# Optimization experiments

Measured on AMD Instinct MI355X. Metric: run time of the kernel, lower is better.

The kernel has to match this reference:

```python
import math
import jax, jax.numpy as jnp
from jax import lax
import numpy as np

D_MODEL = 1024
BATCH = 4
SEQ = 4096
DEPTH = 2

HEAD_DIM = 64
SSM_HEADS = 16
SSM_HEAD_DIM = HEAD_DIM
SSM_D_INNER = SSM_HEADS * SSM_HEAD_DIM
SSM_GROUPS = 2
SSM_HEADS_PER_GROUP = SSM_HEADS // SSM_GROUPS
SSM_STATE = 128
SSM_CONV = 4
SSM_CHUNK = 128
SSM_CONV_DIM = SSM_D_INNER + 2 * SSM_GROUPS * SSM_STATE
SB_HEADS = 8
SB_WIDTH = SB_HEADS * HEAD_DIM
DIFF_HEADS = 4
DIFF_QK_DIM = HEAD_DIM
DIFF_V_DIM = 2 * HEAD_DIM
DIFF_QK_WIDTH = DIFF_HEADS * 2 * DIFF_QK_DIM
DIFF_WIDTH = DIFF_HEADS * DIFF_V_DIM
MIX_WIDTH = SSM_D_INNER + SB_WIDTH + DIFF_WIDTH
IN_SPLITS = (SSM_D_INNER, SSM_CONV_DIM, SSM_HEADS,
             SB_WIDTH, SB_WIDTH, SB_WIDTH,
             DIFF_QK_WIDTH, DIFF_QK_WIDTH, DIFF_WIDTH)
IN_DIM = sum(IN_SPLITS)
D_FF = 2816
FFN_HALF = 0.5
N_REL_BUCKETS = 32
REL_MAX_DIST = 128
Q_BLOCK = 128
N_MOD = 9
EPS = 1e-6


def _rmsnorm(x, g):
    xf = x.astype(jnp.float32)
    y = xf * lax.rsqrt(jnp.mean(xf * xf, axis=-1, keepdims=True) + EPS)
    return (y * g.astype(jnp.float32)).astype(x.dtype)


def _modulate(h, shift, scale):
    return h * (1 + scale[:, None, :]) + shift[:, None, :]


def _swiglu(h, w13, w2):
    a, u = jnp.split(h @ w13, 2, axis=-1)
    return (jax.nn.silu(a) * u) @ w2


def _causal_depthwise_conv(u, w, b):
    k = w.shape[-1]
    rhs = jnp.transpose(w)[:, None, :].astype(u.dtype)
    out = lax.conv_general_dilated(u, rhs, window_strides=(1,), padding=[(k - 1, 0)],
                                   dimension_numbers=("NWC", "WIO", "NWC"),
                                   feature_group_count=u.shape[-1])
    return out + b.astype(u.dtype)


def _t5_bucket(dist):
    max_exact = N_REL_BUCKETS // 2
    d = jnp.maximum(dist.astype(jnp.float32), float(max_exact))
    large = max_exact + (jnp.log(d / max_exact) / math.log(REL_MAX_DIST / max_exact)
                         * (N_REL_BUCKETS - max_exact)).astype(jnp.int32)
    large = jnp.minimum(large, N_REL_BUCKETS - 1)
    return jnp.where(dist < max_exact, dist, large)


def _sweep_query_blocks(fn, seq):
    starts = jnp.arange(seq // Q_BLOCK, dtype=jnp.int32) * Q_BLOCK
    out = lax.map(fn, starts)
    nb, b, qb = out.shape[:3]
    return jnp.moveaxis(out, 0, 1).reshape((b, nb * qb) + out.shape[3:])


def _ssd_mixer(z, xbc, dt_raw, conv_w, conv_b, dt_bias, a_log, d_skip, norm_g):
    f32 = jnp.float32
    b, s, _ = z.shape
    nc = s // SSM_CHUNK
    xbc = jax.nn.silu(_causal_depthwise_conv(xbc, conv_w, conv_b))
    xs, bm, cm = jnp.split(xbc, [SSM_D_INNER, SSM_D_INNER + SSM_GROUPS * SSM_STATE], axis=-1)
    dt = jax.nn.softplus(dt_raw.astype(f32) + dt_bias.astype(f32))
    a = -jnp.exp(a_log.astype(f32))
    xh = xs.astype(f32).reshape(b, s, SSM_HEADS, SSM_HEAD_DIM)
    xd = (xh * dt[..., None]).reshape(b, nc, SSM_CHUNK, SSM_GROUPS, SSM_HEADS_PER_GROUP, SSM_HEAD_DIM)
    bc = bm.astype(f32).reshape(b, nc, SSM_CHUNK, SSM_GROUPS, SSM_STATE)
    cc = cm.astype(f32).reshape(b, nc, SSM_CHUNK, SSM_GROUPS, SSM_STATE)
    da = (dt * a).reshape(b, nc, SSM_CHUNK, SSM_GROUPS, SSM_HEADS_PER_GROUP)
    da = jnp.transpose(da, (0, 3, 4, 1, 2))
    a_cum = jnp.cumsum(da, axis=-1)
    causal = jnp.tril(jnp.ones((SSM_CHUNK, SSM_CHUNK), dtype=bool))
    seg = a_cum[..., :, None] - a_cum[..., None, :]
    decay = jnp.exp(jnp.where(causal, seg, -jnp.inf))
    cb = jnp.einsum("bclgn,bcsgn->bgcls", cc, bc)
    y_diag = jnp.einsum("bgecls,bcsgep->bclgep", cb[:, :, None] * decay, xd)
    decay_to_end = jnp.exp(a_cum[..., -1:] - a_cum)
    chunk_states = jnp.einsum("bclgn,bgecl,bclgep->bcgepn", bc, decay_to_end, xd)
    chunk_decay = jnp.exp(a_cum[..., -1])

    def carry_state(h, inp):
        st, dec = inp
        return h * dec[..., None, None] + st, h

    h0 = jnp.zeros_like(chunk_states[:, 0])
    _, prev = lax.scan(carry_state, h0,
                       (jnp.moveaxis(chunk_states, 1, 0), jnp.moveaxis(chunk_decay, -1, 0)))
    prev = jnp.moveaxis(prev, 0, 1)
    y_off = jnp.einsum("bclgn,bcgepn,bgecl->bclgep", cc, prev, jnp.exp(a_cum))
    y = (y_diag + y_off).reshape(b, s, SSM_HEADS, SSM_HEAD_DIM) + d_skip.astype(f32)[:, None] * xh
    y = y.reshape(b, s, SSM_D_INNER) * jax.nn.silu(z.astype(f32))
    yg = y.reshape(b, s, SSM_GROUPS, SSM_D_INNER // SSM_GROUPS)
    yg = yg * lax.rsqrt(jnp.mean(yg * yg, axis=-1, keepdims=True) + EPS)
    return (yg.reshape(b, s, SSM_D_INNER) * norm_g.astype(f32)).astype(z.dtype)


def _stick_breaking_attention(q, k, v):
    b, s, h, d = q.shape
    scale = d ** -0.5
    kpos = jnp.arange(s, dtype=jnp.int32)

    def block(start):
        qb = lax.dynamic_slice_in_dim(q, start, Q_BLOCK, axis=1)
        qpos = start + jnp.arange(Q_BLOCK, dtype=jnp.int32)
        strict = kpos[None, :] < qpos[:, None]
        logits = jnp.einsum("bqhd,bkhd->bhqk", qb, k).astype(jnp.float32) * scale
        log_1m_beta = jnp.where(strict, jax.nn.log_sigmoid(-logits), 0.0)
        log_stick = lax.cumsum(log_1m_beta, axis=3, reverse=True) - log_1m_beta
        weights = jnp.where(strict, jnp.exp(jax.nn.log_sigmoid(logits) + log_stick), 0.0)
        return jnp.einsum("bhqk,bkhd->bqhd", weights.astype(v.dtype), v)

    return _sweep_query_blocks(block, s).reshape(b, s, h * d)


def _diff_attention(q, k, v, rel_bias, lam, lambda_init, subln_g):
    b, s, h, _, dk = q.shape
    scale = dk ** -0.5
    kpos = jnp.arange(s, dtype=jnp.int32)

    def block(start):
        qb = lax.dynamic_slice_in_dim(q, start, Q_BLOCK, axis=1)
        qpos = start + jnp.arange(Q_BLOCK, dtype=jnp.int32)
        causal = kpos[None, :] <= qpos[:, None]
        bucket = _t5_bucket(jnp.maximum(qpos[:, None] - kpos[None, :], 0))
        bias = jnp.transpose(rel_bias[bucket], (2, 0, 1)).astype(jnp.float32)
        logits = jnp.einsum("bqhmd,bkhmd->bmhqk", qb, k).astype(jnp.float32) * scale + bias
        p = jax.nn.softmax(jnp.where(causal, logits, -jnp.inf), axis=-1)
        attn = p[:, 0] - lam * p[:, 1]
        return jnp.einsum("bhqk,bkhe->bqhe", attn.astype(v.dtype), v)

    o = _sweep_query_blocks(block, s)
    o = _rmsnorm(o, subln_g) * (1.0 - lambda_init)
    return o.reshape(b, s, h * DIFF_V_DIM)


def _hybrid_mixer(h, w_in, conv_w, conv_b, dt_bias, a_log, d_skip, ssm_norm,
                  lq1, lk1, lq2, lk2, subln_g, rel_bias, w_out, lambda_init):
    b, s, _ = h.shape
    offsets = [int(o) for o in np.cumsum(IN_SPLITS)[:-1]]
    z, xbc, dt_raw, sq, sk, sv, dq, dkk, dv = jnp.split(h @ w_in, offsets, axis=-1)
    y_ssm = _ssd_mixer(z, xbc, dt_raw, conv_w, conv_b, dt_bias, a_log, d_skip, ssm_norm)
    y_sb = _stick_breaking_attention(sq.reshape(b, s, SB_HEADS, HEAD_DIM),
                                     sk.reshape(b, s, SB_HEADS, HEAD_DIM),
                                     sv.reshape(b, s, SB_HEADS, HEAD_DIM))
    lam = (jnp.exp(jnp.sum(lq1.astype(jnp.float32) * lk1.astype(jnp.float32)))
           - jnp.exp(jnp.sum(lq2.astype(jnp.float32) * lk2.astype(jnp.float32))) + lambda_init)
    y_diff = _diff_attention(dq.reshape(b, s, DIFF_HEADS, 2, DIFF_QK_DIM),
                             dkk.reshape(b, s, DIFF_HEADS, 2, DIFF_QK_DIM),
                             dv.reshape(b, s, DIFF_HEADS, DIFF_V_DIM),
                             rel_bias, lam, lambda_init, subln_g)
    y = jnp.concatenate([y_ssm.astype(h.dtype), y_sb.astype(h.dtype), y_diff.astype(h.dtype)], axis=-1)
    return y @ w_out


def setup_inputs(seed: int = 0) -> dict:
    key = jax.random.key(seed)
    ks = jax.random.split(key, 32)
    f32 = jnp.float32

    def nrm(k, shape, scale):
        return jax.random.normal(k, shape, f32) * scale

    def gain(k, shape):
        return 1.0 + 0.01 * jax.random.normal(k, shape, f32)

    gate_rows = jnp.zeros((N_MOD, D_MODEL), f32).at[2::3].set(1.0).reshape(-1)
    dt = jnp.exp(jax.random.uniform(ks[9], (DEPTH, SSM_HEADS), f32)
                 * (math.log(0.1) - math.log(0.001)) + math.log(0.001))
    dt = jnp.maximum(dt, 1e-4)
    return {
        "x": jax.random.normal(ks[0], (BATCH, SEQ, D_MODEL), f32),
        "c": jax.random.normal(ks[1], (BATCH, D_MODEL), f32),
        "ada_w": nrm(ks[2], (DEPTH, D_MODEL, N_MOD * D_MODEL), 0.1 * D_MODEL ** -0.5),
        "ada_b": 0.01 * jax.random.normal(ks[3], (DEPTH, N_MOD * D_MODEL), f32) + gate_rows,
        "ffn1_norm": gain(ks[4], (DEPTH, D_MODEL)),
        "ffn1_w13": nrm(ks[5], (DEPTH, D_MODEL, 2 * D_FF), D_MODEL ** -0.5),
        "ffn1_w2": nrm(ks[6], (DEPTH, D_FF, D_MODEL), D_FF ** -0.5),
        "mix_norm": gain(ks[7], (DEPTH, D_MODEL)),
        "w_in": nrm(ks[8], (DEPTH, D_MODEL, IN_DIM), D_MODEL ** -0.5),
        "ssm_conv_w": nrm(ks[10], (DEPTH, SSM_CONV_DIM, SSM_CONV), SSM_CONV ** -0.5),
        "ssm_conv_b": nrm(ks[11], (DEPTH, SSM_CONV_DIM), 0.01),
        "ssm_dt_bias": dt + jnp.log(-jnp.expm1(-dt)),
        "ssm_a_log": jnp.log(jax.random.uniform(ks[12], (DEPTH, SSM_HEADS), f32, 1.0, 16.0)),
        "ssm_d": gain(ks[13], (DEPTH, SSM_HEADS)),
        "ssm_norm": gain(ks[14], (DEPTH, SSM_D_INNER)),
        "diff_lambda_q1": nrm(ks[15], (DEPTH, DIFF_QK_DIM), 0.1),
        "diff_lambda_k1": nrm(ks[16], (DEPTH, DIFF_QK_DIM), 0.1),
        "diff_lambda_q2": nrm(ks[17], (DEPTH, DIFF_QK_DIM), 0.1),
        "diff_lambda_k2": nrm(ks[18], (DEPTH, DIFF_QK_DIM), 0.1),
        "diff_subln": gain(ks[19], (DEPTH, DIFF_V_DIM)),
        "rel_bias": nrm(ks[20], (N_REL_BUCKETS, DIFF_HEADS), 0.5),
        "w_out": nrm(ks[21], (DEPTH, MIX_WIDTH, D_MODEL), MIX_WIDTH ** -0.5),
        "ffn2_norm": gain(ks[22], (DEPTH, D_MODEL)),
        "ffn2_w13": nrm(ks[23], (DEPTH, D_MODEL, 2 * D_FF), D_MODEL ** -0.5),
        "ffn2_w2": nrm(ks[24], (DEPTH, D_FF, D_MODEL), D_FF ** -0.5),
        "final_norm": gain(ks[25], (D_MODEL,)),
    }


def reference(x, c, ada_w, ada_b, ffn1_norm, ffn1_w13, ffn1_w2, mix_norm, w_in,
              ssm_conv_w, ssm_conv_b, ssm_dt_bias, ssm_a_log, ssm_d, ssm_norm,
              diff_lambda_q1, diff_lambda_k1, diff_lambda_q2, diff_lambda_k2, diff_subln,
              rel_bias, w_out, ffn2_norm, ffn2_w13, ffn2_w2, final_norm):
    b = x.shape[0]
    cond = jax.nn.silu(c)
    for l in range(DEPTH):
        mod = (cond @ ada_w[l] + ada_b[l]).reshape(b, N_MOD, D_MODEL)
        h = _modulate(_rmsnorm(x, ffn1_norm[l]), mod[:, 0], mod[:, 1])
        x = x + FFN_HALF * mod[:, 2][:, None, :] * _swiglu(h, ffn1_w13[l], ffn1_w2[l])
        lambda_init = 0.8 - 0.6 * math.exp(-0.3 * l)
        h = _modulate(_rmsnorm(x, mix_norm[l]), mod[:, 3], mod[:, 4])
# ... rest of the reference not shown
```

## Files before the change

### kernel.hip

```cpp
#include <hip/hip_runtime.h>
#include <cstdio>
#include <cstdint>
#include <cmath>

#define DEV __device__ __forceinline__
#define LAS __attribute__((address_space(3)))
typedef unsigned short bf16_t;
typedef unsigned u32x4 __attribute__((ext_vector_type(4)));
typedef unsigned u32x2 __attribute__((ext_vector_type(2)));
typedef float f32x4 __attribute__((ext_vector_type(4)));

constexpr int D = 1024, NB = 4, S = 4096, M = NB * S, NL = 2, DFF = 2816, MODW = 9 * D;
constexpr int PW = 5632, NIN = 5888;
constexpr int PZ = 0, PSQ = 1024, PDQ = 1536, PSK = 2048, PSV = 2560, PDK = 3072, PDV = 3584, PXBC = 4096;
constexpr int PXS = PXBC, PBM = PXBC + 1024, PCM = PXBC + 1280;
constexpr int CH = 128, NCHUNK = S / CH, GCH = NB * NCHUNK;
constexpr float EPS = 1e-6f;
constexpr int NTHREADS = 512, NWAVES = 8;

constexpr size_t KiB = 1024, MiB = 1024 * 1024;
constexpr size_t WS_BAR = 0;
constexpr size_t WS_MOD = 64 * KiB;
constexpr size_t WS_ROWSS = 352 * KiB;
constexpr size_t WS_CD = 480 * KiB;
// ... 392 lines not shown
    if constexpr (!ALIGN_EPI) { if (wr == 0) PG8_BAR; }
    PG8_BAR;
    if constexpr (Epi::AFTER_DRAIN) { E.fused(acc, cur, wr, wc, fr, fq, lds, wid, lane); S.done(cur); }
#undef PG8_SA
#undef PG8_SB
#undef PG8_STAGE
#undef PG8_LDA
#undef PG8_LDB
#undef PG8_MMA
#undef PG8_WAIT_V
#undef PG8_WAIT_L
#undef PG8_BAR
#undef PG8_SCHED
}
}
DEV void ph_conv(const Params& p, int l, int tid) {
    bf16_t* P = (bf16_t*)(p.ws + WS_P); const bf16_t* HALO = (const bf16_t*)(p.ws + WS_HALO);
    const float* cw = p.in[I_CW] + (size_t)l * 1536 * 4; const float* cb = p.in[I_CB] + (size_t)l * 1536;
    for (int task = BIDX * NTHREADS + tid; task < GCH * 768; task += GDIM * NTHREADS) {
        const int gc = task / 768, ch = (task % 768) * 2; const int r0 = gc * CH;
        const f32x4 w0 = *(const f32x4*)(cw + ch * 4), w1 = *(const f32x4*)(cw + ch * 4 + 4); const float b0 = cb[ch], b1 = cb[ch + 1];
        float a3 = 0.f, a2 = 0.f, a1 = 0.f, c3 = 0.f, c2 = 0.f, c1 = 0.f;
        if (gc % NCHUNK != 0) { const bf16_t* hp = HALO + (size_t)gc * 3 * 1536 + ch;
            const unsigned h0 = *(const unsigned*)(hp), h1 = *(const unsigned*)(hp + 1536), h2 = *(const unsigned*)(hp + 2 * 1536);
            a3 = bflo(h0); c3 = bfhi(h0); a2 = bflo(h1); c2 = bfhi(h1); a1 = bflo(h2); c1 = bfhi(h2); }
        unsigned* col = (unsigned*)(P + (size_t)r0 * PW + PXBC + ch);
        for (int i = 0; i < CH; ++i) {
            const unsigned raw = col[(size_t)i * (PW / 2)]; const float a0 = bflo(raw), c0 = bfhi(raw);
            const float ya = b0 + w0.x * a3 + w0.y * a2 + w0.z * a1 + w0.w * a0, yc = b1 + w1.x * c3 + w1.y * c2 + w1.z * c1 + w1.w * c0;
            col[(size_t)i * (PW / 2)] = pk2(siluf(ya), siluf(yc));
            a3 = a2; a2 = a1; a1 = a0; c3 = c2; c2 = c1; c1 = c0;
        }
    }
}

DEV void ssd_head_scalars(const Params& p, int l, int r0, int h, LAS float* s_dt, LAS float* s_ac, int tid, int wave, int lane) {
    const float* DT = (const float*)(p.ws + WS_DT);
    if (tid < CH) { const float dtv = softplusf(DT[(size_t)(r0 + tid) * 16 + h] + p.in[I_DTB][l * 16 + h]); s_dt[tid] = dtv; s_ac[tid] = dtv * (-__expf(p.in[I_ALOG][l * 16 + h])); }
    __syncthreads();
    if (wave == 0) { const float v0 = s_ac[2 * lane], v1 = s_ac[2 * lane + 1]; const float s = v0 + v1; const float inc = wave_incl_scan(s, lane); s_ac[2 * lane] = inc - s + v0; s_ac[2 * lane + 1] = inc; }
    __syncthreads();
}
DEV void ph_ssd_state(const Params& p, int l, LAS unsigned char* lds, int tid, int wave, int lane) {
    LAS bf16_t* Bs = (LAS bf16_t*)lds;
    LAS float* xdd = (LAS float*)(lds + 34816);
    LAS float* s_dt = (LAS float*)(lds + 34816 + 32768);
// ... 11 lines not shown
          for (int q = 0; q < 2; ++q) { const u32x4 v = *(const u32x4*)(src + q * 8); LAS float* d = xdd + row * 64 + p0 + q * 8;
              d[0] = bflo(v.x) * f; d[1] = bfhi(v.x) * f; d[2] = bflo(v.y) * f; d[3] = bfhi(v.y) * f; d[4] = bflo(v.z) * f; d[5] = bfhi(v.z) * f; d[6] = bflo(v.w) * f; d[7] = bfhi(v.w) * f; } }
        __syncthreads();
        const int pp = tid >> 3, ng = tid & 7; float acc[16];
#pragma unroll
        for (int j = 0; j < 16; ++j) acc[j] = 0.f;
        for (int ll = 0; ll < CH; ++ll) { const float xv = xdd[ll * 64 + pp]; const u32x4 b0 = *(const LAS u32x4*)(Bs + ll * 136 + ng * 16), b1 = *(const LAS u32x4*)(Bs + ll * 136 + ng * 16 + 8);
            acc[0] += xv * bflo(b0.x); acc[1] += xv * bfhi(b0.x); acc[2] += xv * bflo(b0.y); acc[3] += xv * bfhi(b0.y); acc[4] += xv * bflo(b0.z); acc[5] += xv * bfhi(b0.z); acc[6] += xv * bflo(b0.w); acc[7] += xv * bfhi(b0.w);
            acc[8] += xv * bflo(b1.x); acc[9] += xv * bfhi(b1.x); acc[10] += xv * bflo(b1.y); acc[11] += xv * bfhi(b1.y); acc[12] += xv * bflo(b1.z); acc[13] += xv * bfhi(b1.z); acc[14] += xv * bflo(b1.w); acc[15] += xv * bfhi(b1.w); }
        float* dst = ST + (((size_t)gc * 16 + h) * 64 + pp) * 128 + ng * 16;
#pragma unroll
        for (int q = 0; q < 4; ++q) *(f32x4*)(dst + q * 4) = (f32x4){acc[q * 4], acc[q * 4 + 1], acc[q * 4 + 2], acc[q * 4 + 3]};
        if (tid == 0) CD[gc * 16 + h] = __expf(s_ac[127]);
    }
}
DEV void ph_ssd_scan(const Params& p, int tid) {
    float* ST = (float*)(p.ws + WS_ST); const float* CD = (const float*)(p.ws + WS_CD);
    for (int e = BIDX * NTHREADS + tid; e < NB * 16 * 64 * 128; e += GDIM * NTHREADS) {
        const int b = e >> 17, h = (e >> 13) & 15, pn = e & 8191; float hc = 0.f;
        for (int c = 0; c < NCHUNK; ++c) { const int gc = b * NCHUNK + c; const size_t idx = ((size_t)gc * 16 + h) * 8192 + pn; const float t = ST[idx]; ST[idx] = hc; hc = hc * CD[gc * 16 + h] + t; }
    }
}
DEV void ph_ssd_out(const Params& p, int l, LAS unsigned char* lds, int tid, int wave, int lane) {
    LAS bf16_t* Cs = (LAS bf16_t*)lds;
    LAS bf16_t* Bs = (LAS bf16_t*)(lds + 34816);
    LAS float* prev = (LAS float*)(lds + 34816);
    LAS bf16_t* CBs = (LAS bf16_t*)(lds + 2 * 34816);
    LAS float* xd = (LAS float*)(lds + 3 * 34816);
    LAS float* s_dt = (LAS float*)(lds + 4 * 34816); LAS float* s_ac = s_dt + 128; LAS float* s_ss = s_dt + 256;
    bf16_t* P = (bf16_t*)(p.ws + WS_P); const float* ST = (const float*)(p.ws + WS_ST); float* ROWSS = (float*)(p.ws + WS_ROWSS);
    for (int unit = BIDX; unit < GCH * 2; unit += GDIM) {
        const int gc = unit >> 1, g = unit & 1, r0 = gc * CH;
        __syncthreads();
        { const int row = tid >> 2, c0 = (tid & 3) * 32; const bf16_t* sc = P + (size_t)(r0 + row) * PW + PCM + g * 128 + c0; const bf16_t* sb = P + (size_t)(r0 + row) * PW + PBM + g * 128 + c0;
#pragma unroll
// ... 352 lines not shown
    asm volatile("s_waitcnt lgkmcnt(0)":::"memory");
    #pragma unroll
    for(int i=0;i<4;++i){const int row=i*8+(lane_e>>3),ch=lane_e&7; const u32x4 v=*(const u32x4*)(stg+row*64+ch*8); ATTN_STORE16(Ow+(long)row*OPITCH+ch*8,v);} }
  asm volatile("s_waitcnt lgkmcnt(0)\n\ts_barrier":::"memory");
  #undef DMA_K
  #undef DMA_V
  #undef CMASK
  #undef BIASQ
  #undef BIASADD
  #undef START
  #undef RESC
  #undef ROT
}
constexpr int ATTN_LDS_BYTES=LDS_BYTES;
constexpr int SB_KB=0, SB_VB=16384, SB_FLG=32768, SB_OST=33024, SB_LDS=SB_OST+NW*4096;
__device__ __forceinline__ void sb_unit(int b,int qb,bf16*Qp,const bf16*__restrict__ Kp,const bf16*__restrict__ Vp,char*shm,const int tid){
  const int lane=tid&63,r32=lane&31,hi=lane>>5; const int wid=__builtin_amdgcn_readfirstlane(tid>>6);
  const long rowbase=(long)b*SEQ; const int q0=qb*QB;
  bf16*Qw=Qp+(rowbase+q0+wid*QBLK)*DM;
  bf16x8 qr[4];
  #pragma unroll
  for(int d0=0;d0<4;++d0)qr[d0]=*reinterpret_cast<const bf16x8*>(&Qw[(long)r32*DM+d0*16+hi*8]);
  bf16x8 UA,UB,ONES;
  #pragma unroll
  for(int j=0;j<8;++j){ const int kvp=8*(j>>2)+4*hi+(j&3); UA[j]=(kvp>r32)?(short)0x3F80:(short)0; UB[j]=(kvp+16>r32)?(short)0x3F80:(short)0; ONES[j]=(short)0x3F80; }
  float z0_=0.f;asm volatile("":"+v"(z0_));
  f32x16 o[2]; float R=z0_;
  #pragma unroll
  for(int r=0;r<16;++r){o[0][r]=z0_;o[1][r]=z0_;}
  const int qw0=q0+wid*QBLK, qabs=qw0+r32;
  const int NT=(q0+QB)/KVBLK;
// ... 52 lines not shown
    __syncthreads();
    int alld=1;
    #pragma unroll
    for(int w=0;w<NW;++w)alld&=flg[w];
    if(alld||kt==0)break;
    --kt;cur^=1;
  }
  { int lane_e=lane; asm volatile("":"+v"(lane_e)); const int r32e=lane_e&31,hie=lane_e>>5;
    bf16*stg=(bf16*)(shm+SB_OST)+wid*2048;
    #pragma unroll
    for(int r=0;r<16;++r){const int orow=crow(r,hie);
      #pragma unroll
      for(int d0=0;d0<2;++d0)stg[orow*64+d0*32+r32e]=__float2bfloat16(o[d0][r]);}
    asm volatile("s_waitcnt lgkmcnt(0)":::"memory");
    #pragma unroll
    for(int i=0;i<4;++i){const int row=i*8+(lane_e>>3),ch=lane_e&7; const u32x4 v=*(const u32x4*)(stg+row*64+ch*8); *(u32x4*)(Qw+(long)row*DM+ch*8)=v;} }
  __syncthreads();
}
__device__ __forceinline__ void sb_attn_phase(char*lds,bf16*P,int vcu,int G,const int tid){
  #pragma unroll 1
  for(int u=vcu;u<512;u+=G){ int u_=u; asm volatile("":"+s"(u_)); int tid_=tid; asm volatile("":"+v"(tid_));
    const int qb=u_&15,bh=u_>>4,h=bh&7,b=bh>>3;
    sb_unit(b,qb,P+1024+h*64,P+2048+h*64,P+2560+h*64,lds,tid_); }
}
constexpr int SO_C=0, SO_CBT=32768, SO_XD=73728, SO_SC=139264, SO_END=SO_SC+4096;
__device__ __forceinline__ bf16x8 vfrag(lds_cptr vb,int i){ const s16x4 lo=vtr(vb+((i>>2)*4096+(i&3)*1024)), hh=vtr(vb+((i>>2)*4096+(i&3)*1024+512)); return (bf16x8){lo[0],lo[1],lo[2],lo[3],hh[0],hh[1],hh[2],hh[3]}; }
__device__ __forceinline__ float bfl(unsigned w){return __uint_as_float(w<<16);} __device__ __forceinline__ float bfh(unsigned w){return __uint_as_float(w&0xffff0000u);}
__device__ __forceinline__ float lane_get_f(float v,int src){ return __int_as_float(__builtin_amdgcn_ds_bpermute(src<<2,__float_as_int(v))); }
__device__ __forceinline__ void ssd_scalars(__attribute__((address_space(3))) float*sc,const float*DT,int r0,int h,float dtb,float alog,int lane){
  const float a2=-__expf(alog)*1.4426950408889634f;
  float d0=DT[(size_t)(r0+2*lane)*16+h]+dtb, d1=DT[(size_t)(r0+2*lane+1)*16+h]+dtb;
  d0=__builtin_fmaxf(d0,0.f)+__logf(1.f+__expf(-__builtin_fabsf(d0))); d1=__builtin_fmaxf(d1,0.f)+__logf(1.f+__expf(-__builtin_fabsf(d1)));
  const float v0=d0*a2,v1=d1*a2; float s=v0+v1;
  #pragma unroll
  for(int o=1;o<64;o<<=1){ const float t=lane_get_f(s,lane-o); if(lane>=o)s+=t; }
  sc[2*lane]=s-v1; sc[2*lane+1]=s; sc[128+2*lane]=d0; sc[128+2*lane+1]=d1;
  asm volatile("s_waitcnt lgkmcnt(0)":::"memory");
}
__device__ __forceinline__ void ssd_out_unit(int gc,int g,bf16*P,const float*ST,const float*DT,const float*dtb,const float*alog,const float*dsk,char*shm,const int tid){
  const int lane=tid&63,r32=lane&31,hi=lane>>5; const int wid=__builtin_amdgcn_readfirstlane(tid>>6); const int e=wid>>1,pr=wid&1;
  const int r0=gc*128; const lds_cptr s3=(lds_cptr)shm;
  typedef __attribute__((address_space(3))) u32x4* lds_u4p; typedef __attribute__((address_space(3))) float* lds_fp;
  #define MF(a,b,c) __builtin_amdgcn_mfma_f32_32x32x16_bf16(a,b,c,0,0,0)
  #pragma unroll
  for(int i=0;i<4;++i){ const int q=tid+512*i,row=q&127,ch=q>>7; *(lds_u4p)(s3+SO_C+ch*2048+row*16)=*(const u32x4*)(P+(size_t)(r0+row)*DM+5376+g*128+ch*8); }
  __syncthreads();
  for(int blk=wid;blk<10;blk+=8){ const int lb=(blk<1)?0:(blk<3)?1:(blk<6)?2:3, sb=blk-lb*(lb+1)/2; f32x16 acc={};
    const bf16*bp=P+(size_t)(r0+32*sb+r32)*DM+5120+g*128+8*hi;
    #pragma unroll
    for(int ks=0;ks<8;++ks){ const bf16x8 a=*reinterpret_cast<const bf16x8*>(bp+16*ks); const bf16x8 b=*(const __attribute__((address_space(3))) bf16x8*)(s3+SO_C+(2*ks+hi)*2048+(32*lb+r32)*16); acc=MF(a,b,acc); }
    #pragma unroll
    for(int r=0;r<16;++r)*(lds_fp)(s3+SO_CBT+blk*4096+r*256+lane*4)=acc[r]; }
  #pragma unroll 1
  for(int rd=0;rd<2;++rd){
    __syncthreads();
    const int h=8*g+4*rd+e;
    const lds_fp sc=(lds_fp)(s3+SO_SC+e*1024);
    ssd_scalars(sc,DT,r0,h,dtb[h],alog[h],lane);
    #pragma unroll
    for(int i=0;i<8;++i){ const int row=64*pr+16*(i&3)+(lane>>2); const u32x4 v=*(const u32x4*)(P+(size_t)(r0+row)*DM+4096+h*64+(i>>2)*32+(lane&3)*8); const float f=sc[128+row];
      u32x4 w; w.x=cvtpk_s(bfl(v.x)*f,bfh(v.x)*f); w.y=cvtpk_s(bfl(v.y)*f,bfh(v.y)*f); w.z=cvtpk_s(bfl(v.z)*f,bfh(v.z)*f); w.w=cvtpk_s(bfl(v.w)*f,bfh(v.w)*f);
      *(lds_u4p)(s3+SO_XD+e*16384+pr*8192+i*1024+lane*16)=w; }
    __syncthreads();
    const float dh=dsk[h];
    #pragma unroll 1
    for(int li=0;li<2;++li){ const int lb=pr?(1+li):(3*li);
      f32x16 acc[2]; acc[0]=f32x16{}; acc[1]=f32x16{};
      const float*pp=ST+(((size_t)gc*16+h)*64+r32)*128+8*hi;
      #pragma unroll
      for(int ks=0;ks<8;++ks){ const bf16x8 a=*(const __attribute__((address_space(3))) bf16x8*)(s3+SO_C+(2*ks+hi)*2048+(32*lb+r32)*16);
        #pragma unroll
        for(int pb=0;pb<2;++pb){ const float*q=pp+(size_t)pb*32*128+16*ks; const f32x4 x0=*(const f32x4*)q,x1=*(const f32x4*)(q+4);
          u32x4 w; w.x=cvtpk_s(x0[0],x0[1]); w.y=cvtpk_s(x0[2],x0[3]); w.z=cvtpk_s(x1[0],x1[1]); w.w=cvtpk_s(x1[2],x1[3]);
          acc[pb]=MF(a,__builtin_bit_cast(bf16x8,w),acc[pb]); } }
      #pragma unroll
      for(int r=0;r<16;++r){ const float f=__builtin_amdgcn_exp2f(sc[32*lb+crow(r,hi)]); acc[0][r]*=f; acc[1][r]*=f; }
      const float al=sc[32*lb+r32];
      for(int sb=0;sb<=lb;++sb){ const int blk=lb*(lb+1)/2+sb; float gv[16];
        #pragma unroll
        for(int r=0;r<16;++r){ const float c=*(lds_fp)(s3+SO_CBT+blk*4096+r*256+lane*4); const int sr=crow(r,hi);
          const float v=c*__builtin_amdgcn_exp2f(al-sc[32*sb+sr]); gv[r]=(sb==lb&&sr>r32)?0.f:v; }
        u32x4 w0,w1; w0.x=cvtpk_s(gv[0],gv[1]); w0.y=cvtpk_s(gv[2],gv[3]); w0.z=cvtpk_s(gv[4],gv[5]); w0.w=cvtpk_s(gv[6],gv[7]);
        w1.x=cvtpk_s(gv[8],gv[9]); w1.y=cvtpk_s(gv[10],gv[11]); w1.z=cvtpk_s(gv[12],gv[13]); w1.w=cvtpk_s(gv[14],gv[15]);
        const lds_cptr vb=s3+SO_XD+e*16384+(sb>>1)*8192+((lane>>4)&1)*32+(lane&3)*8+(4*hi+((lane&15)>>2))*64;
        #pragma unroll
        for(int pb=0;pb<2;++pb){ acc[pb]=MF(__builtin_bit_cast(bf16x8,w0),vfrag(vb,(sb&1)*2+4*pb),acc[pb]); acc[pb]=MF(__builtin_bit_cast(bf16x8,w1),vfrag(vb,(sb&1)*2+1+4*pb),acc[pb]); } }
      #pragma unroll
      for(int pb=0;pb<2;++pb)
        #pragma unroll
        for(int r=0;r<16;++r){ bf16*zp=P+(size_t)(r0+32*lb+crow(r,hi))*DM+h*64+32*pb+r32; const float x=__bfloat162float(zp[4096]),z=__bfloat162float(zp[0]);
          const float v=(acc[pb][r]+dh*x)*z*__builtin_amdgcn_rcpf(1.f+__expf(-z)); zp[0]=__float2bfloat16(v); }
    }
  }
  #undef MF
  __syncthreads();
}
constexpr int SS_B=0, SS_X=32768, SS_SC=98304, SS_END=SS_SC+4096;
__device__ __forceinline__ void ssd_state_unit(int gc,int g,const bf16*P,float*ST,float*CD,const float*DT,const float*dtb,const float*alog,char*shm,const int tid){
  const int lane=tid&63,r32=lane&31,hi=lane>>5; const int wid=__builtin_amdgcn_readfirstlane(tid>>6); const int e=wid>>1,pr=wid&1;
  const int r0=gc*128; const lds_cptr s3=(lds_cptr)shm;
  typedef __attribute__((address_space(3))) u32x4* lds_u4p; typedef __attribute__((address_space(3))) float* lds_fp;
  #pragma unroll
  for(int i=0;i<4;++i){ const int row=64*(i>>1)+16*(wid&3)+(lane>>2),col=64*(i&1)+(wid>>2)*32+(lane&3)*8;
    *(lds_u4p)(s3+SS_B+i*8192+wid*1024+lane*16)=*(const u32x4*)(P+(size_t)(r0+row)*DM+5120+g*128+col); }
  const int voff=((lane>>4)&1)*32+(lane&3)*8+(4*hi+((lane&15)>>2))*64;
  #pragma unroll 1
// ... 129 lines not shown
    q.out = pp->out; q.ws = pp->ws; return q; }
#define KARGS() const __attribute__((address_space(4))) Params* pp_ = (const __attribute__((address_space(4))) Params*)__builtin_amdgcn_kernarg_segment_ptr(); asm volatile("" : "+s"(pp_)); const Params p = load_params(pp_)
__global__ void __launch_bounds__(NTHREADS, 2) mk_fwd(Params p_arg) {
    extern __shared__ __attribute__((aligned(16))) unsigned char lds_raw[];
    LAS unsigned char* lds = (LAS unsigned char*)lds_raw;
    volatile LAS unsigned* MISC = (volatile LAS unsigned*)(lds + LDS_MISC_OFF);
    const int wave_s = __builtin_amdgcn_readfirstlane((int)threadIdx.x >> 6);
    if (threadIdx.x < 16) MISC[threadIdx.x] = 0u;
    __syncthreads();
    { KARGS(); (void)xcd_barrier_post((unsigned*)(p.ws + WS_BAR), MISC + 8); }
#define IDS() KARGS(); const int wave = wave_s; const int lane = olane(); const int tid = wave * 64 + lane; const int gw = BIDX * NWAVES + wave, ngw = GDIM * NWAVES; (void)lane; (void)gw; (void)ngw; \
    bf16_t* wt = (bf16_t*)(p.ws + WS_WT); bf16_t* XN = (bf16_t*)(p.ws + WS_XN); bf16_t* P = (bf16_t*)(p.ws + WS_P); bf16_t* H = (bf16_t*)(p.ws + WS_H); (void)wt; (void)XN; (void)P; (void)H; \
    const float* modl = (const float*)(p.ws + WS_MOD) + (size_t)l * NB * MODW; const float* xin = (l == 0) ? p.in[I_X] : p.out; (void)modl; (void)xin;
#define GEMM(A_, lda_, W_, N_, K_, EPI, ...) do { pg8::Gemm g{A_, W_, M, N_, K_, lda_}; pg8::StaticOrder So; So.init(M, N_, (int)GDIM, (int)BIDX); pg8::EPI E{__VA_ARGS__}; \
        pg8::gemm_phase<pg8::EPI, pg8::StaticOrder, true, true>(lds, g, So, E, tid); } while (0)
#define SYNC() do { KARGS(); XcdBarrier bar_; bar_.bar = (unsigned*)(p.ws + WS_BAR); bar_.x = xb_xcc_id(); bar_.st = (volatile LAS unsigned*)(lds + LDS_MISC_OFF) + 8; bar_.lead = (wave_s == 0) && (olane() == 0); xcd_barrier(bar_); } while (0)
#pragma unroll 1
    for (int l = 0; l < NL; ++l) {
        { IDS(); ph_convert(p, l, lds, gw, ngw, wave, lane); if (l == 0) ph_mod(p, lds, tid, wave, lane); }
        SYNC();
        { IDS(); ph_norm(xin, p.in[I_N1] + (size_t)l * D, modl, 0, 1, XN, gw, ngw, lane); }
        SYNC();
        { IDS(); GEMM(XN, D, wt + WT_13A / 2, 2 * DFF, D, EpiSwigluT, H); }
        SYNC();
        { IDS(); GEMM(H, DFF, wt + WT_2A / 2, D, DFF, EpiResidT, xin, p.out, modl + 2 * D, 0.5f); }
        SYNC();
        { IDS(); ph_norm(p.out, p.in[I_NM] + (size_t)l * D, modl, 3, 4, XN, gw, ngw, lane); }
        SYNC();
        { IDS(); GEMM(XN, D, wt + WT_IN / 2, NIN, D, EpiInT, P, (float*)(p.ws + WS_DT), (bf16_t*)(p.ws + WS_HALO)); }
        SYNC();
        { IDS(); ph_conv(p, l, tid); }
        SYNC();
        { IDS(); const int G = GDIM;
#pragma unroll 1
          for (int unit = BIDX; unit < GCH * 2; unit += G) { int u_ = unit; asm volatile("" : "+s"(u_)); int tid_ = tid; asm volatile("" : "+v"(tid_));
            attn_body::ssd_state_unit(u_ >> 1, u_ & 1, (const attn_body::bf16*)P, (float*)(p.ws + WS_ST), (float*)(p.ws + WS_CD), (const float*)(p.ws + WS_DT), p.in[I_DTB] + l * 16, p.in[I_ALOG] + l * 16, (char*)lds_raw, tid_); } }
        { IDS(); const int G = GDIM, bid = BIDX; const int vcu = (G % 8 == 0) ? (bid % 8) * (G / 8) + bid / 8 : bid;
          attn_body::sb_attn_phase((char*)lds_raw, (attn_body::bf16*)P, vcu, G, tid); }
        { IDS(); __syncthreads(); ph_diff_table(p, lds, tid); __syncthreads(); const int G = GDIM, bid = BIDX; const int vcu = (G % 8 == 0) ? (bid % 8) * (G / 8) + bid / 8 : bid;
          attn_body::diff_attn_phase<8>((char*)lds_raw, (const attn_body::bf16*)P, (attn_body::bf16*)(p.ws + WS_OD), (const LAS float*)(lds + LDS_TAB_OFF), vcu, G, tid); }
        SYNC();
        { IDS(); ph_ssd_scan(p, tid); }
        SYNC();
        { IDS(); const int G = GDIM;
#pragma unroll 1
          for (int unit = BIDX; unit < GCH * 2; unit += G) { int u_ = unit; asm volatile("" : "+s"(u_)); int tid_ = tid; asm volatile("" : "+v"(tid_));
            attn_body::ssd_out_unit(u_ >> 1, u_ & 1, (attn_body::bf16*)P, (const float*)(p.ws + WS_ST), (const float*)(p.ws + WS_DT), p.in[I_DTB] + l * 16, p.in[I_ALOG] + l * 16, p.in[I_SD] + l * 16, (char*)lds_raw, tid_); } }
        SYNC();
        { IDS(); ph_mixfinal(p, l, gw, ngw, lane); ph_diff_combine(p, l, gw, ngw, lane); }
        SYNC();
        { IDS(); GEMM(P, PW, wt + WT_OUT / 2, D, 2048, EpiResidT, p.out, p.out, modl + 5 * D, 1.0f); }
        SYNC();
        { IDS(); ph_norm(p.out, p.in[I_N2] + (size_t)l * D, modl, 6, 7, XN, gw, ngw, lane); }
        SYNC();
        { IDS(); GEMM(XN, D, wt + WT_13B / 2, 2 * DFF, D, EpiSwigluT, H); }
        SYNC();
        { IDS(); GEMM(H, DFF, wt + WT_2B / 2, D, DFF, EpiResidT, p.out, p.out, modl + 8 * D, 0.5f); }
        SYNC();
    }
    { const int l = 0; IDS(); ph_final_norm(p.out, p.in[I_FN], gw, ngw, lane); }
}

// ... 19 lines not shown
```

Before: 2.911 ms.

## Restructure SSD output unit, batch loads in conv and chunk scan

```diff
diff --git a/kernel.hip b/kernel.hip
--- a/kernel.hip
+++ b/kernel.hip
@@ -430,7 +430,7 @@
 #undef PG8_SCHED
 }
 }
-DEV void ph_conv(const Params& p, int l, int tid) {
+DEV void ph_conv(const Params& p, int l, int tid, const bool st = true) {
     bf16_t* P = (bf16_t*)(p.ws + WS_P); const bf16_t* HALO = (const bf16_t*)(p.ws + WS_HALO);
     const float* cw = p.in[I_CW] + (size_t)l * 1536 * 4; const float* cb = p.in[I_CB] + (size_t)l * 1536;
     for (int task = BIDX * NTHREADS + tid; task < GCH * 768; task += GDIM * NTHREADS) {
@@ -441,11 +441,18 @@
             const unsigned h0 = *(const unsigned*)(hp), h1 = *(const unsigned*)(hp + 1536), h2 = *(const unsigned*)(hp + 2 * 1536);
             a3 = bflo(h0); c3 = bfhi(h0); a2 = bflo(h1); c2 = bfhi(h1); a1 = bflo(h2); c1 = bfhi(h2); }
         unsigned* col = (unsigned*)(P + (size_t)r0 * PW + PXBC + ch);
-        for (int i = 0; i < CH; ++i) {
-            const unsigned raw = col[(size_t)i * (PW / 2)]; const float a0 = bflo(raw), c0 = bfhi(raw);
-            const float ya = b0 + w0.x * a3 + w0.y * a2 + w0.z * a1 + w0.w * a0, yc = b1 + w1.x * c3 + w1.y * c2 + w1.z * c1 + w1.w * c0;
-            col[(size_t)i * (PW / 2)] = pk2(siluf(ya), siluf(yc));
-            a3 = a2; a2 = a1; a1 = a0; c3 = c2; c2 = c1; c1 = c0;
+#pragma unroll 1
+        for (int i0 = 0; i0 < CH; i0 += 32) {
+            unsigned raw[32];
+#pragma unroll
+            for (int i = 0; i < 32; ++i) raw[i] = col[(size_t)(i0 + i) * (PW / 2)];
+#pragma unroll
+            for (int i = 0; i < 32; ++i) {
+                const float a0 = bflo(raw[i]), c0 = bfhi(raw[i]);
+                const float ya = b0 + w0.x * a3 + w0.y * a2 + w0.z * a1 + w0.w * a0, yc = b1 + w1.x * c3 + w1.y * c2 + w1.z * c1 + w1.w * c0;
+                { const unsigned w_ = pk2(siluf(ya), siluf(yc)); if (st) col[(size_t)(i0 + i) * (PW / 2)] = w_; else asm volatile("" :: "v"(w_)); }
+                a3 = a2; a2 = a1; a1 = a0; c3 = c2; c2 = c1; c1 = c0;
+            }
         }
     }
 }
@@ -487,11 +494,15 @@
         if (tid == 0) CD[gc * 16 + h] = __expf(s_ac[127]);
     }
 }
-DEV void ph_ssd_scan(const Params& p, int tid) {
+DEV void ph_ssd_scan(const Params& p, int tid, const bool st = true) {
     float* ST = (float*)(p.ws + WS_ST); const float* CD = (const float*)(p.ws + WS_CD);
     for (int e = BIDX * NTHREADS + tid; e < NB * 16 * 64 * 128; e += GDIM * NTHREADS) {
-        const int b = e >> 17, h = (e >> 13) & 15, pn = e & 8191; float hc = 0.f;
-        for (int c = 0; c < NCHUNK; ++c) { const int gc = b * NCHUNK + c; const size_t idx = ((size_t)gc * 16 + h) * 8192 + pn; const float t = ST[idx]; ST[idx] = hc; hc = hc * CD[gc * 16 + h] + t; }
+        const int b = e >> 17, h = (e >> 13) & 15, pn = e & 8191; float hc = 0.f; float t[NCHUNK];
+        float* base = ST + ((size_t)(b * NCHUNK) * 16 + h) * 8192 + pn;
+#pragma unroll
+        for (int c = 0; c < NCHUNK; ++c) t[c] = base[(size_t)c * 16 * 8192];
+#pragma unroll
+        for (int c = 0; c < NCHUNK; ++c) { if (st) base[(size_t)c * 16 * 8192] = hc; else asm volatile("" :: "v"(hc)); hc = hc * CD[(b * NCHUNK + c) * 16 + h] + t[c]; }
     }
 }
 DEV void ph_ssd_out(const Params& p, int l, LAS unsigned char* lds, int tid, int wave, int lane) {
@@ -874,7 +885,7 @@
 }
 constexpr int ATTN_LDS_BYTES=LDS_BYTES;
 constexpr int SB_KB=0, SB_VB=16384, SB_FLG=32768, SB_OST=33024, SB_LDS=SB_OST+NW*4096;
-__device__ __forceinline__ void sb_unit(int b,int qb,bf16*Qp,const bf16*__restrict__ Kp,const bf16*__restrict__ Vp,char*shm,const int tid){
+__device__ __forceinline__ void sb_unit(int b,int qb,bf16*Qp,const bf16*__restrict__ Kp,const bf16*__restrict__ Vp,char*shm,const int tid,const bool st){
   const int lane=tid&63,r32=lane&31,hi=lane>>5; const int wid=__builtin_amdgcn_readfirstlane(tid>>6);
   const long rowbase=(long)b*SEQ; const int q0=qb*QB;
   bf16*Qw=Qp+(rowbase+q0+wid*QBLK)*DM;
@@ -957,16 +968,16 @@
       for(int d0=0;d0<2;++d0)stg[orow*64+d0*32+r32e]=__float2bfloat16(o[d0][r]);}
     asm volatile("s_waitcnt lgkmcnt(0)":::"memory");
     #pragma unroll
-    for(int i=0;i<4;++i){const int row=i*8+(lane_e>>3),ch=lane_e&7; const u32x4 v=*(const u32x4*)(stg+row*64+ch*8); *(u32x4*)(Qw+(long)row*DM+ch*8)=v;} }
+    for(int i=0;i<4;++i){const int row=i*8+(lane_e>>3),ch=lane_e&7; const u32x4 v=*(const u32x4*)(stg+row*64+ch*8); if(st)*(u32x4*)(Qw+(long)row*DM+ch*8)=v; else asm volatile(""::"v"(v));} }
   __syncthreads();
 }
-__device__ __forceinline__ void sb_attn_phase(char*lds,bf16*P,int vcu,int G,const int tid){
+__device__ __forceinline__ void sb_attn_phase(char*lds,bf16*P,int vcu,int G,const int tid,const bool st=true){
   #pragma unroll 1
   for(int u=vcu;u<512;u+=G){ int u_=u; asm volatile("":"+s"(u_)); int tid_=tid; asm volatile("":"+v"(tid_));
     const int qb=u_&15,bh=u_>>4,h=bh&7,b=bh>>3;
-    sb_unit(b,qb,P+1024+h*64,P+2048+h*64,P+2560+h*64,lds,tid_); }
-}
-constexpr int SO_C=0, SO_CBT=32768, SO_XD=73728, SO_SC=139264, SO_END=SO_SC+4096;
+    sb_unit(b,qb,P+1024+h*64,P+2048+h*64,P+2560+h*64,lds,tid_,st); }
+}
+constexpr int SO_CBT=0, SO_XD=40960, SO_PV=73728, SO_SC=106496, SO_STG=108544, SO_END=SO_STG+8*2048;
 __device__ __forceinline__ bf16x8 vfrag(lds_cptr vb,int i){ const s16x4 lo=vtr(vb+((i>>2)*4096+(i&3)*1024)), hh=vtr(vb+((i>>2)*4096+(i&3)*1024+512)); return (bf16x8){lo[0],lo[1],lo[2],lo[3],hh[0],hh[1],hh[2],hh[3]}; }
 __device__ __forceinline__ float bfl(unsigned w){return __uint_as_float(w<<16);} __device__ __forceinline__ float bfh(unsigned w){return __uint_as_float(w&0xffff0000u);}
 __device__ __forceinline__ float lane_get_f(float v,int src){ return __int_as_float(__builtin_amdgcn_ds_bpermute(src<<2,__float_as_int(v))); }
@@ -980,59 +991,70 @@
   sc[2*lane]=s-v1; sc[2*lane+1]=s; sc[128+2*lane]=d0; sc[128+2*lane+1]=d1;
   asm volatile("s_waitcnt lgkmcnt(0)":::"memory");
 }
-__device__ __forceinline__ void ssd_out_unit(int gc,int g,bf16*P,const float*ST,const float*DT,const float*dtb,const float*alog,const float*dsk,char*shm,const int tid){
-  const int lane=tid&63,r32=lane&31,hi=lane>>5; const int wid=__builtin_amdgcn_readfirstlane(tid>>6); const int e=wid>>1,pr=wid&1;
+__device__ __forceinline__ void ssd_out_unit(int gc,int g,bf16*P,const float*ST,const float*DT,const float*dtb,const float*alog,const float*dsk,char*shm,const int tid,const bool st=true,const int skip=0){
+  const int lane=tid&63,r32=lane&31,hi=lane>>5; const int wid=__builtin_amdgcn_readfirstlane(tid>>6); const int e=wid>>2,q4=wid&3,pr=q4>>1,pb=q4&1;
   const int r0=gc*128; const lds_cptr s3=(lds_cptr)shm;
-  typedef __attribute__((address_space(3))) u32x4* lds_u4p; typedef __attribute__((address_space(3))) float* lds_fp;
+  typedef __attribute__((address_space(3))) u32x4* lds_u4p; typedef __attribute__((address_space(3))) float* lds_fp; typedef __attribute__((address_space(3))) unsigned short* lds_hp;
   #define MF(a,b,c) __builtin_amdgcn_mfma_f32_32x32x16_bf16(a,b,c,0,0,0)
-  #pragma unroll
-  for(int i=0;i<4;++i){ const int q=tid+512*i,row=q&127,ch=q>>7; *(lds_u4p)(s3+SO_C+ch*2048+row*16)=*(const u32x4*)(P+(size_t)(r0+row)*DM+5376+g*128+ch*8); }
-  __syncthreads();
   for(int blk=wid;blk<10;blk+=8){ const int lb=(blk<1)?0:(blk<3)?1:(blk<6)?2:3, sb=blk-lb*(lb+1)/2; f32x16 acc={};
-    const bf16*bp=P+(size_t)(r0+32*sb+r32)*DM+5120+g*128+8*hi;
+    const bf16*bp=P+(size_t)(r0+32*sb+r32)*DM+5120+g*128+8*hi; const bf16*cp=P+(size_t)(r0+32*lb+r32)*DM+5376+g*128+8*hi;
     #pragma unroll
-    for(int ks=0;ks<8;++ks){ const bf16x8 a=*reinterpret_cast<const bf16x8*>(bp+16*ks); const bf16x8 b=*(const __attribute__((address_space(3))) bf16x8*)(s3+SO_C+(2*ks+hi)*2048+(32*lb+r32)*16); acc=MF(a,b,acc); }
+    for(int ks=0;ks<8;++ks){ const bf16x8 a=*reinterpret_cast<const bf16x8*>(bp+16*ks); const bf16x8 b=*reinterpret_cast<const bf16x8*>(cp+16*ks); acc=MF(a,b,acc); }
     #pragma unroll
     for(int r=0;r<16;++r)*(lds_fp)(s3+SO_CBT+blk*4096+r*256+lane*4)=acc[r]; }
   #pragma unroll 1
-  for(int rd=0;rd<2;++rd){
+  for(int rd=0;rd<4;++rd){
     __syncthreads();
-    const int h=8*g+4*rd+e;
+    const int h=8*g+2*rd+e;
     const lds_fp sc=(lds_fp)(s3+SO_SC+e*1024);
     ssd_scalars(sc,DT,r0,h,dtb[h],alog[h],lane);
     #pragma unroll
-    for(int i=0;i<8;++i){ const int row=64*pr+16*(i&3)+(lane>>2); const u32x4 v=*(const u32x4*)(P+(size_t)(r0+row)*DM+4096+h*64+(i>>2)*32+(lane&3)*8); const float f=sc[128+row];
+    for(int j=0;j<4;++j){ const int row=64*pr+16*j+(lane>>2); const u32x4 v=*(const u32x4*)(P+(size_t)(r0+row)*DM+4096+h*64+pb*32+(lane&3)*8); const float f=sc[128+row];
       u32x4 w; w.x=cvtpk_s(bfl(v.x)*f,bfh(v.x)*f); w.y=cvtpk_s(bfl(v.y)*f,bfh(v.y)*f); w.z=cvtpk_s(bfl(v.z)*f,bfh(v.z)*f); w.w=cvtpk_s(bfl(v.w)*f,bfh(v.w)*f);
-      *(lds_u4p)(s3+SO_XD+e*16384+pr*8192+i*1024+lane*16)=w; }
+      *(lds_u4p)(s3+SO_XD+e*16384+pr*8192+(4*pb+j)*1024+lane*16)=w; }
+    { const float*sp=ST+(((size_t)gc*16+h)*64+lane)*128+32*q4;
+      #pragma unroll
+      for(int j=0;j<4;++j){ const f32x4 x0=*(const f32x4*)(sp+8*j),x1=*(const f32x4*)(sp+8*j+4); u32x4 w; w.x=cvtpk_s(x0[0],x0[1]); w.y=cvtpk_s(x0[2],x0[3]); w.z=cvtpk_s(x1[0],x1[1]); w.w=cvtpk_s(x1[2],x1[3]);
+        *(lds_u4p)(s3+SO_PV+e*16384+(4*q4+j)*1024+lane*16)=w; } }
     __syncthreads();
     const float dh=dsk[h];
+    const lds_cptr stg=s3+SO_STG+wid*2048;
     #pragma unroll 1
     for(int li=0;li<2;++li){ const int lb=pr?(1+li):(3*li);
-      f32x16 acc[2]; acc[0]=f32x16{}; acc[1]=f32x16{};
-      const float*pp=ST+(((size_t)gc*16+h)*64+r32)*128+8*hi;
-      #pragma unroll
-      for(int ks=0;ks<8;++ks){ const bf16x8 a=*(const __attribute__((address_space(3))) bf16x8*)(s3+SO_C+(2*ks+hi)*2048+(32*lb+r32)*16);
-        #pragma unroll
-        for(int pb=0;pb<2;++pb){ const float*q=pp+(size_t)pb*32*128+16*ks; const f32x4 x0=*(const f32x4*)q,x1=*(const f32x4*)(q+4);
-          u32x4 w; w.x=cvtpk_s(x0[0],x0[1]); w.y=cvtpk_s(x0[2],x0[3]); w.z=cvtpk_s(x1[0],x1[1]); w.w=cvtpk_s(x1[2],x1[3]);
-          acc[pb]=MF(a,__builtin_bit_cast(bf16x8,w),acc[pb]); } }
-      #pragma unroll
-      for(int r=0;r<16;++r){ const float f=__builtin_amdgcn_exp2f(sc[32*lb+crow(r,hi)]); acc[0][r]*=f; acc[1][r]*=f; }
+      bf16*zt=P+(size_t)(r0+32*lb+(lane>>2))*DM+h*64+32*pb+(lane&3)*8; u32x4 zr[2];
+      #pragma unroll
+      for(int i=0;i<2;++i)zr[i]=*(const u32x4*)(zt+(size_t)i*16*DM);
+      f32x16 acc=f32x16{};
+      const bf16*cp=P+(size_t)(r0+32*lb+r32)*DM+5376+g*128+8*hi;
+      if(!(skip&2))
+      #pragma unroll
+      for(int ks=0;ks<8;++ks){ const bf16x8 a=*reinterpret_cast<const bf16x8*>(cp+16*ks); const bf16x8 bq=*(const __attribute__((address_space(3))) bf16x8*)(s3+SO_PV+e*16384+(2*ks+hi)*1024+(32*pb+r32)*16); acc=MF(a,bq,acc); }
+      #pragma unroll
+      for(int r=0;r<16;++r)acc[r]*=__builtin_amdgcn_exp2f(sc[32*lb+crow(r,hi)]);
       const float al=sc[32*lb+r32];
-      for(int sb=0;sb<=lb;++sb){ const int blk=lb*(lb+1)/2+sb; float gv[16];
+      if(!(skip&4))for(int sb=0;sb<=lb;++sb){ const int blk=lb*(lb+1)/2+sb; float gv[16];
         #pragma unroll
         for(int r=0;r<16;++r){ const float c=*(lds_fp)(s3+SO_CBT+blk*4096+r*256+lane*4); const int sr=crow(r,hi);
           const float v=c*__builtin_amdgcn_exp2f(al-sc[32*sb+sr]); gv[r]=(sb==lb&&sr>r32)?0.f:v; }
         u32x4 w0,w1; w0.x=cvtpk_s(gv[0],gv[1]); w0.y=cvtpk_s(gv[2],gv[3]); w0.z=cvtpk_s(gv[4],gv[5]); w0.w=cvtpk_s(gv[6],gv[7]);
         w1.x=cvtpk_s(gv[8],gv[9]); w1.y=cvtpk_s(gv[10],gv[11]); w1.z=cvtpk_s(gv[12],gv[13]); w1.w=cvtpk_s(gv[14],gv[15]);
         const lds_cptr vb=s3+SO_XD+e*16384+(sb>>1)*8192+((lane>>4)&1)*32+(lane&3)*8+(4*hi+((lane&15)>>2))*64;
-        #pragma unroll
-        for(int pb=0;pb<2;++pb){ acc[pb]=MF(__builtin_bit_cast(bf16x8,w0),vfrag(vb,(sb&1)*2+4*pb),acc[pb]); acc[pb]=MF(__builtin_bit_cast(bf16x8,w1),vfrag(vb,(sb&1)*2+1+4*pb),acc[pb]); } }
-      #pragma unroll
-      for(int pb=0;pb<2;++pb)
-        #pragma unroll
-        for(int r=0;r<16;++r){ bf16*zp=P+(size_t)(r0+32*lb+crow(r,hi))*DM+h*64+32*pb+r32; const float x=__bfloat162float(zp[4096]),z=__bfloat162float(zp[0]);
-          const float v=(acc[pb][r]+dh*x)*z*__builtin_amdgcn_rcpf(1.f+__expf(-z)); zp[0]=__float2bfloat16(v); }
+        acc=MF(__builtin_bit_cast(bf16x8,w0),vfrag(vb,(sb&1)*2+4*pb),acc); acc=MF(__builtin_bit_cast(bf16x8,w1),vfrag(vb,(sb&1)*2+1+4*pb),acc); }
+      if(skip&8){ asm volatile(""::"v"(acc),"v"(zr[0]),"v"(zr[1])); continue; }
+      #pragma unroll
+      for(int i=0;i<2;++i)*(lds_u4p)(stg+(i*16+(lane>>2))*64+(lane&3)*16)=zr[i];
+      asm volatile("s_waitcnt lgkmcnt(0)":::"memory");
+      const lds_cptr xim=s3+SO_XD+e*16384+(lb>>1)*8192+pb*4096+(32*(lb&1))*64+r32*2;
+      float vv[16];
+      #pragma unroll
+      for(int r=0;r<16;++r){ const int rr=crow(r,hi); const float z=__uint_as_float((unsigned)*(const lds_hp)(stg+rr*64+r32*2)<<16);
+        const float xd=__uint_as_float((unsigned)*(const lds_hp)(xim+rr*64)<<16); const float x=xd*__builtin_amdgcn_rcpf(sc[128+32*lb+rr]);
+        vv[r]=(acc[r]+dh*x)*z*__builtin_amdgcn_rcpf(1.f+__expf(-z)); }
+      #pragma unroll
+      for(int r=0;r<16;++r)*(lds_hp)(stg+crow(r,hi)*64+r32*2)=(unsigned short)(cvtpk_s(vv[r],0.f)&0xffffu);
+      asm volatile("s_waitcnt lgkmcnt(0)":::"memory");
+      #pragma unroll
+      for(int i=0;i<2;++i){ const u32x4 v=*(const lds_u4p)(stg+(i*16+(lane>>2))*64+(lane&3)*16); if(st)*(u32x4*)(zt+(size_t)i*16*DM)=v; else asm volatile(""::"v"(v)); }
     }
   }
   #undef MF
@@ -1192,38 +1214,71 @@
     const float* modl = (const float*)(p.ws + WS_MOD) + (size_t)l * NB * MODW; const float* xin = (l == 0) ? p.in[I_X] : p.out; (void)modl; (void)xin;
 #define GEMM(A_, lda_, W_, N_, K_, EPI, ...) do { pg8::Gemm g{A_, W_, M, N_, K_, lda_}; pg8::StaticOrder So; So.init(M, N_, (int)GDIM, (int)BIDX); pg8::EPI E{__VA_ARGS__}; \
         pg8::gemm_phase<pg8::EPI, pg8::StaticOrder, true, true>(lds, g, So, E, tid); } while (0)
-#define SYNC() do { KARGS(); XcdBarrier bar_; bar_.bar = (unsigned*)(p.ws + WS_BAR); bar_.x = xb_xcc_id(); bar_.st = (volatile LAS unsigned*)(lds + LDS_MISC_OFF) + 8; bar_.lead = (wave_s == 0) && (olane() == 0); xcd_barrier(bar_); } while (0)
+#define SYNC() do { KARGS(); XcdBarrier bar_; bar_.bar = (unsigned*)(p.ws + WS_BAR); bar_.x = xb_xcc_id(); bar_.st = (volatile LAS unsigned*)(lds + LDS_MISC_OFF) + 8; bar_.lead = (wave_s == 0) && (olane() == 0); xcd_barrier(bar_); if (PROBE == 7) xcd_barrier(bar_); } while (0)
+#ifndef PROBE
+#define PROBE 0
+#endif
+#ifndef PROBE_SKIP
+#define PROBE_SKIP 0
+#endif
 #pragma unroll 1
     for (int l = 0; l < NL; ++l) {
         { IDS(); ph_convert(p, l, lds, gw, ngw, wave, lane); if (l == 0) ph_mod(p, lds, tid, wave, lane); }
+#if PROBE == 5
+        { IDS(); __syncthreads(); ph_convert(p, l, lds, gw, ngw, wave, lane); }
+#endif
         SYNC();
         { IDS(); ph_norm(xin, p.in[I_N1] + (size_t)l * D, modl, 0, 1, XN, gw, ngw, lane); }
+#if PROBE == 4
+        { IDS(); ph_norm(xin, p.in[I_N1] + (size_t)l * D, modl, 0, 1, XN, gw, ngw, lane); }
+#endif
         SYNC();
         { IDS(); GEMM(XN, D, wt + WT_13A / 2, 2 * DFF, D, EpiSwigluT, H); }
+#if PROBE == 1
+        { IDS(); GEMM(XN, D, wt + WT_13A / 2, 2 * DFF, D, EpiSwigluT, H); }
+#endif
         SYNC();
         { IDS(); GEMM(H, DFF, wt + WT_2A / 2, D, DFF, EpiResidT, xin, p.out, modl + 2 * D, 0.5f); }
         SYNC();
         { IDS(); ph_norm(p.out, p.in[I_NM] + (size_t)l * D, modl, 3, 4, XN, gw, ngw, lane); }
         SYNC();
         { IDS(); GEMM(XN, D, wt + WT_IN / 2, NIN, D, EpiInT, P, (float*)(p.ws + WS_DT), (bf16_t*)(p.ws + WS_HALO)); }
-        SYNC();
+#if PROBE == 2
+        { IDS(); GEMM(XN, D, wt + WT_IN / 2, NIN, D, EpiInT, P, (float*)(p.ws + WS_DT), (bf16_t*)(p.ws + WS_HALO)); }
+#endif
+        SYNC();
+#if PROBE == 11
+        { IDS(); ph_conv(p, l, tid, false); }
+#endif
         { IDS(); ph_conv(p, l, tid); }
         SYNC();
         { IDS(); const int G = GDIM;
 #pragma unroll 1
+          for (int rep_ = (PROBE == 6 ? 0 : 1); rep_ < 2; ++rep_)
           for (int unit = BIDX; unit < GCH * 2; unit += G) { int u_ = unit; asm volatile("" : "+s"(u_)); int tid_ = tid; asm volatile("" : "+v"(tid_));
             attn_body::ssd_state_unit(u_ >> 1, u_ & 1, (const attn_body::bf16*)P, (float*)(p.ws + WS_ST), (float*)(p.ws + WS_CD), (const float*)(p.ws + WS_DT), p.in[I_DTB] + l * 16, p.in[I_ALOG] + l * 16, (char*)lds_raw, tid_); } }
         { IDS(); const int G = GDIM, bid = BIDX; const int vcu = (G % 8 == 0) ? (bid % 8) * (G / 8) + bid / 8 : bid;
+#if PROBE == 8
+          attn_body::sb_attn_phase((char*)lds_raw, (attn_body::bf16*)P, vcu, G, tid, false);
+#endif
           attn_body::sb_attn_phase((char*)lds_raw, (attn_body::bf16*)P, vcu, G, tid); }
         { IDS(); __syncthreads(); ph_diff_table(p, lds, tid); __syncthreads(); const int G = GDIM, bid = BIDX; const int vcu = (G % 8 == 0) ? (bid % 8) * (G / 8) + bid / 8 : bid;
           attn_body::diff_attn_phase<8>((char*)lds_raw, (const attn_body::bf16*)P, (attn_body::bf16*)(p.ws + WS_OD), (const LAS float*)(lds + LDS_TAB_OFF), vcu, G, tid); }
-        SYNC();
+#if PROBE == 3
+        { IDS(); __syncthreads(); ph_diff_table(p, lds, tid); __syncthreads(); const int G = GDIM, bid = BIDX; const int vcu = (G % 8 == 0) ? (bid % 8) * (G / 8) + bid / 8 : bid;
+          attn_body::diff_attn_phase<8>((char*)lds_raw, (const attn_body::bf16*)P, (attn_body::bf16*)(p.ws + WS_OD), (const LAS float*)(lds + LDS_TAB_OFF), vcu, G, tid); }
+#endif
+        SYNC();
+#if PROBE == 10
+        { IDS(); ph_ssd_scan(p, tid, false); }
+#endif
         { IDS(); ph_ssd_scan(p, tid); }
         SYNC();
         { IDS(); const int G = GDIM;
 #pragma unroll 1
+          for (int rep_ = (PROBE == 9 ? 0 : 1); rep_ < 2; ++rep_)
           for (int unit = BIDX; unit < GCH * 2; unit += G) { int u_ = unit; asm volatile("" : "+s"(u_)); int tid_ = tid; asm volatile("" : "+v"(tid_));
-            attn_body::ssd_out_unit(u_ >> 1, u_ & 1, (attn_body::bf16*)P, (const float*)(p.ws + WS_ST), (const float*)(p.ws + WS_DT), p.in[I_DTB] + l * 16, p.in[I_ALOG] + l * 16, p.in[I_SD] + l * 16, (char*)lds_raw, tid_); } }
+            attn_body::ssd_out_unit(u_ >> 1, u_ & 1, (attn_body::bf16*)P, (const float*)(p.ws + WS_ST), (const float*)(p.ws + WS_DT), p.in[I_DTB] + l * 16, p.in[I_ALOG] + l * 16, p.in[I_SD] + l * 16, (char*)lds_raw, tid_, rep_ == 1, rep_ == 1 ? 0 : PROBE_SKIP); } }
         SYNC();
         { IDS(); ph_mixfinal(p, l, gw, ngw, lane); ph_diff_combine(p, l, gw, ngw, lane); }
         SYNC();
```

After: 2.863 ms. Within noise of the previous version (-1.6%).
